# Kernel optimization log

Measured on AMD Instinct MI355X. Metric: run time of the kernel, lower is better.

Reference implementation:

```python
"""Hybrid decoder block: Hymba-style meta tokens, Conformer macaron SwiGLU FFNs, and a
Griffin-style gated parallel merge of two token mixers (Conformer convolution module and
S5 diagonal complex state-space layer).

Inputs:  x (BATCH, SEQ, D_MODEL) float32 plus learned parameters (per-layer tensors carry
         a leading DEPTH axis; meta tokens and final norm are shared).
Output:  (BATCH, SEQ, D_MODEL); the 16 meta-token positions are dropped.
All mixing is causal: the depthwise convolution is left-padded and the SSM is a forward scan.
"""
import math
import jax, jax.numpy as jnp
from jax import lax

D_MODEL = 1024
BATCH = 4
SEQ = 4096
DEPTH = 1

N_META = 16
D_FF = 2816
D_CONV = 512
CONV_WIDTH = 31
D_SSM = 512
SSM_GROUP = 16
N_SSM_GROUPS = D_SSM // SSM_GROUP
SSM_STATE = 64
N_BRANCHES = 2
D_IN = 2 * D_CONV + D_SSM + N_BRANCHES * D_MODEL
DT_MIN = 1e-3
DT_MAX = 1e-1
EPS = 1e-6


def rms_norm(x, g):
    xf = x.astype(jnp.float32)
    y = xf * lax.rsqrt(jnp.mean(xf * xf, axis=-1, keepdims=True) + EPS)
    return (y * g.astype(jnp.float32)).astype(x.dtype)


def swiglu_ffn(x, w1, w3, w2):
    return (jax.nn.silu(x @ w1) * (x @ w3)) @ w2


def conformer_conv_branch(a, dw, dw_b, ln_g, ln_b, w_proj):
    """a: (B, L, 2*D_CONV) pointwise-projected input -> (B, L, D_MODEL)."""
    v, g = jnp.split(a, 2, axis=-1)
    z = v * jax.nn.sigmoid(g)
    z = lax.conv_general_dilated(
        z, dw[:, None, :].astype(z.dtype), window_strides=(1,),
        padding=((CONV_WIDTH - 1, 0),),
        dimension_numbers=("NWC", "WIO", "NWC"),
        feature_group_count=D_CONV) + dw_b
    zf = z.astype(jnp.float32)
    mu = jnp.mean(zf, axis=-1, keepdims=True)
    var = jnp.mean(jnp.square(zf - mu), axis=-1, keepdims=True)
    zf = (zf - mu) * lax.rsqrt(var + EPS) * ln_g.astype(jnp.float32) + ln_b.astype(jnp.float32)
    z = jax.nn.silu(zf).astype(a.dtype)
    return z @ w_proj


def s5_branch(u, lam_re, lam_im, log_dt, b_re, b_im, c_re, c_im, d_skip, w_v, w_g):
    """u: (B, L, D_SSM) -> (B, L, D_MODEL). Grouped MIMO complex-diagonal SSM, ZOH, then GLU."""
    bsz, seq_len, _ = u.shape
    uf = u.astype(jnp.float32).reshape(bsz, seq_len, N_SSM_GROUPS, SSM_GROUP)
    lam = lax.complex(lam_re.astype(jnp.float32), lam_im.astype(jnp.float32))
    dt = jnp.exp(log_dt.astype(jnp.float32))[:, None]
    lam_bar = jnp.exp(lam * dt)
    b = lax.complex(b_re.astype(jnp.float32), b_im.astype(jnp.float32))
    b_bar = ((lam_bar - 1.0) / lam)[..., None] * b
    bu = jnp.einsum("blgh,gph->blgp", uf.astype(jnp.complex64), b_bar)
    a = jnp.broadcast_to(lam_bar, bu.shape)

    def combine(e1, e2):
        a1, s1 = e1
        a2, s2 = e2
        return a1 * a2, a2 * s1 + s2

    _, states = lax.associative_scan(combine, (a, bu), axis=1)
    c = lax.complex(c_re.astype(jnp.float32), c_im.astype(jnp.float32))
    y = jnp.einsum("blgp,ghp->blgh", states, c).real \
        + d_skip.astype(jnp.float32).reshape(N_SSM_GROUPS, SSM_GROUP) * uf
    y = jax.nn.gelu(y.reshape(bsz, seq_len, D_SSM)).astype(u.dtype)
    return (y @ w_v) * jax.nn.sigmoid(y @ w_g)


def setup_inputs(seed: int = 0) -> dict:
    key = jax.random.key(seed)
    ks = jax.random.split(key, 32)
    f32 = jnp.float32
    nrm = lambda k, shape, scale: jax.random.normal(k, shape, f32) * scale
    gain = lambda k, shape: 1.0 + 0.02 * jax.random.normal(k, shape, f32)
    G, P, H = N_SSM_GROUPS, SSM_STATE, SSM_GROUP
    n_idx = jnp.arange(P, dtype=f32)
    return {
        "x": nrm(ks[0], (BATCH, SEQ, D_MODEL), 1.0),
        "meta_tokens": nrm(ks[1], (N_META, D_MODEL), 1.0),
        "ffn1_norm": gain(ks[2], (DEPTH, D_MODEL)),
        "ffn1_w1": nrm(ks[3], (DEPTH, D_MODEL, D_FF), D_MODEL ** -0.5),
        "ffn1_w3": nrm(ks[4], (DEPTH, D_MODEL, D_FF), D_MODEL ** -0.5),
        "ffn1_w2": nrm(ks[5], (DEPTH, D_FF, D_MODEL), D_FF ** -0.5),
        "mix_norm": gain(ks[6], (DEPTH, D_MODEL)),
        "w_in": nrm(ks[7], (DEPTH, D_MODEL, D_IN), D_MODEL ** -0.5),
        "b_gate": nrm(ks[8], (DEPTH, N_BRANCHES * D_MODEL), 0.01),
        "conv_dw": nrm(ks[9], (DEPTH, CONV_WIDTH, D_CONV), CONV_WIDTH ** -0.5),
        "conv_dw_b": nrm(ks[10], (DEPTH, D_CONV), 0.01),
        "conv_ln_g": gain(ks[11], (DEPTH, D_CONV)),
        "conv_ln_b": nrm(ks[12], (DEPTH, D_CONV), 0.01),
        "conv_proj": nrm(ks[13], (DEPTH, D_CONV, D_MODEL), D_CONV ** -0.5),
        "ssm_lam_re": -0.5 + 0.01 * jax.random.normal(ks[14], (DEPTH, G, P), f32),
        "ssm_lam_im": math.pi * n_idx + 0.01 * jax.random.normal(ks[15], (DEPTH, G, P), f32),
        "ssm_log_dt": jax.random.uniform(ks[16], (DEPTH, G), f32,
                                         minval=math.log(DT_MIN), maxval=math.log(DT_MAX)),
        "ssm_b_re": nrm(ks[17], (DEPTH, G, P, H), (2.0 * H) ** -0.5),
        "ssm_b_im": nrm(ks[18], (DEPTH, G, P, H), (2.0 * H) ** -0.5),
        "ssm_c_re": nrm(ks[19], (DEPTH, G, H, P), (2.0 * P) ** -0.5),
        "ssm_c_im": nrm(ks[20], (DEPTH, G, H, P), (2.0 * P) ** -0.5),
        "ssm_d": nrm(ks[21], (DEPTH, D_SSM), 1.0),
        "ssm_w_v": nrm(ks[22], (DEPTH, D_SSM, D_MODEL), D_SSM ** -0.5),
        "ssm_w_g": nrm(ks[23], (DEPTH, D_SSM, D_MODEL), D_SSM ** -0.5),
        "w_out": nrm(ks[24], (DEPTH, D_MODEL, D_MODEL), D_MODEL ** -0.5),
        "ffn2_norm": gain(ks[25], (DEPTH, D_MODEL)),
        "ffn2_w1": nrm(ks[26], (DEPTH, D_MODEL, D_FF), D_MODEL ** -0.5),
        "ffn2_w3": nrm(ks[27], (DEPTH, D_MODEL, D_FF), D_MODEL ** -0.5),
        "ffn2_w2": nrm(ks[28], (DEPTH, D_FF, D_MODEL), D_FF ** -0.5),
        "final_norm": gain(ks[29], (D_MODEL,)),
    }


def reference(x, meta_tokens, ffn1_norm, ffn1_w1, ffn1_w3, ffn1_w2, mix_norm, w_in, b_gate,
              conv_dw, conv_dw_b, conv_ln_g, conv_ln_b, conv_proj,
              ssm_lam_re, ssm_lam_im, ssm_log_dt, ssm_b_re, ssm_b_im, ssm_c_re, ssm_c_im,
              ssm_d, ssm_w_v, ssm_w_g, w_out, ffn2_norm, ffn2_w1, ffn2_w3, ffn2_w2, final_norm):
    bsz = x.shape[0]
    meta = jnp.broadcast_to(meta_tokens[None].astype(x.dtype), (bsz, N_META, D_MODEL))
    h = jnp.concatenate([meta, x], axis=1)
    for l in range(DEPTH):
        h = h + 0.5 * swiglu_ffn(rms_norm(h, ffn1_norm[l]), ffn1_w1[l], ffn1_w3[l], ffn1_w2[l])
        u = rms_norm(h, mix_norm[l])
        proj = u @ w_in[l]
        conv_in, ssm_in, gate_in = jnp.split(proj, [2 * D_CONV, 2 * D_CONV + D_SSM], axis=-1)
        y_conv = conformer_conv_branch(conv_in, conv_dw[l], conv_dw_b[l], conv_ln_g[l],
                                       conv_ln_b[l], conv_proj[l])
        y_ssm = s5_branch(ssm_in, ssm_lam_re[l], ssm_lam_im[l], ssm_log_dt[l], ssm_b_re[l],
                          ssm_b_im[l], ssm_c_re[l], ssm_c_im[l], ssm_d[l], ssm_w_v[l], ssm_w_g[l])
        g_conv, g_ssm = jnp.split(jax.nn.sigmoid(gate_in + b_gate[l]), 2, axis=-1)
        h = h + (g_conv * y_conv + g_ssm * y_ssm) @ w_out[l]
        h = h + 0.5 * swiglu_ffn(rms_norm(h, ffn2_norm[l]), ffn2_w1[l], ffn2_w3[l], ffn2_w2[l])
    h = rms_norm(h, final_norm)
    return h[:, N_META:]
```

## Files before the change

### kernel.hip

```cpp
#include <hip/hip_runtime.h>
#include <cstdio>
#include <cstdint>

#ifndef MK_N_LAUNCHES
#define MK_N_LAUNCHES 1
#endif

__device__ __forceinline__ int lane_id_opaque() { int l; asm volatile("v_mbcnt_lo_u32_b32 %0, -1, 0\n\tv_mbcnt_hi_u32_b32 %0, -1, %0" : "=v"(l)); return l; }
namespace pg8 {
#define PG8_LAS __attribute__((address_space(3)))
typedef unsigned short bf16_t;
typedef short bf16x8 __attribute__((ext_vector_type(8)));
typedef float f32x4 __attribute__((ext_vector_type(4)));
typedef unsigned u32x4 __attribute__((ext_vector_type(4)));
constexpr int BM = 256, BK = 64, HALF = 128, HTB = HALF * BK * 2, STAGE_BYTES = 8 * HTB, NXCD = 8;

__host__ __device__ __forceinline__ int lds_byte(int r, int c) { const int st = (r >> 4) * 2 + (c >> 5), rr = r & 15, cc = c & 31, ob = rr * 64 + cc * 2; return st * 1024 + (ob ^ (((ob >> 9) & 1) << 5)); }
__host__ __device__ __forceinline__ void stage_rc(int b, int& R, int& C) { const int st = b / 1024, sb = b % 1024, swz = sb ^ (((sb >> 9) & 1) << 5); R = (st >> 1) * 16 + swz / 64; C = (st & 1) * 32 + (swz % 64) / 2; }
__host__ __device__ __forceinline__ int perm32(int rho) { const int n = rho >> 4, i = rho & 15; return 8 * (i >> 2) + 4 * n + (i & 3); }

struct Unit { int pm, pn, kind; const char* A; const char* B; };
struct Gemm { int lda, ldb, K; };

__device__ __forceinline__ bool static_tile(int i, int G, int c, int nM, int nN, int WGM  , int& pm, int& pn) {
    const int nwg = nM * nN; const long L = (long)i * G + c; if (L >= nwg) return false;
    int wgid = (int)L; { const int q = nwg / NXCD, r = nwg % NXCD, xcd = wgid % NXCD, off = wgid / NXCD; wgid = (xcd < r ? xcd * (q + 1) : r * (q + 1) + (xcd - r) * q) + off; }
    const int nig = WGM * nN, gid = wgid / nig, fm = gid * WGM, gsz = (nM - fm) < WGM ? (nM - fm) : WGM;
    pm = fm + ((wgid % nig) % gsz); pn = (wgid % nig) / gsz; return true;
}
struct GridOrder {
    int nM, nN, G, c; const char* A; const char* B; size_t tA, tB; int wgm;
    __device__ __forceinline__ bool next(int i, Unit& u) const { int pm, pn; if (!static_tile(i, G, c, nM, nN, wgm, pm, pn)) return false; u.pm = pm; u.pn = pn; u.kind = 0; u.A = A + (size_t)pm * tA; u.B = B + (size_t)pn * tB; return true; }
    __device__ __forceinline__ void a_ready(const Unit&) const {}
    __device__ __forceinline__ void done(const Unit&) const {}
};

__device__ __forceinline__ unsigned cvt_pk_bf16(float lo, float hi) { unsigned r; asm volatile("v_cvt_pk_bf16_f32 %0, %1, %2" : "=v"(r) : "v"(lo), "v"(hi)); return r; }

template <class Epi, class Sched>
__device__ __forceinline__ void gemm_phase(PG8_LAS unsigned char* lds, const int wid  , const Gemm g, const Sched& S, const Epi& E) {
    const int lane = lane_id_opaque(), tid = wid * 64 + lane, wr = wid >> 2, wc = wid & 3, fr = lane & 15, fq = lane >> 4;
    const int K = g.K, nt = K / BK;
    unsigned voffA[2], voffB[2];
#pragma unroll
    for (int i = 0; i < 2; ++i) { int R, C; stage_rc(tid * 16 + i * 8192, R, C); const int Rb = (R & ~31) + perm32(R & 31);
        voffA[i] = (unsigned)(R * g.lda + C) * 2u; voffB[i] = (unsigned)(Rb * g.ldb + C) * 2u; }
    const size_t kstep = (size_t)(BK * 2);
    const size_t hstepA = (size_t)HALF * g.lda * 2, hstepB = (size_t)HALF * g.ldb * 2;
    const unsigned ldsw = (unsigned)wid * 1024u;
    const int aoff = lds_byte(wr * 64 + fr, fq * 8), boff = lds_byte(wc * 32 + fr, fq * 8);
#define PG8_SA(b, h) (((b) * 2 + (h)) * HTB)
#define PG8_SB(b, h) ((4 + (b) * 2 + (h)) * HTB)
#define PG8_STAGE(bufoff, gbase, voff) do { _Pragma("unroll") for (int _i = 0; _i < 2; ++_i) \
        __builtin_amdgcn_global_load_lds((const unsigned*)((const char*)(gbase) + (voff)[_i]), (PG8_LAS unsigned*)(lds + (bufoff) + ldsw + _i * 8192), 16, 0, 0); } while (0)
#define PG8_LDA(dst, b, h) do { _Pragma("unroll") for (int m = 0; m < 4; ++m) _Pragma("unroll") for (int k = 0; k < 2; ++k) dst[m][k] = *(const PG8_LAS bf16x8*)(lds + PG8_SA(b, h) + aoff + m * 2048 + k * 1024); } while (0)
#define PG8_LDB(dst, b, h) do { _Pragma("unroll") for (int n = 0; n < 2; ++n) _Pragma("unroll") for (int k = 0; k < 2; ++k) dst[n][k] = *(const PG8_LAS bf16x8*)(lds + PG8_SB(b, h) + boff + n * 2048 + k * 1024); } while (0)
#define PG8_MMA(ai, bj, At, Bt) do { __builtin_amdgcn_s_setprio(1); _Pragma("unroll") for (int m = 0; m < 4; ++m) _Pragma("unroll") for (int n = 0; n < 2; ++n) _Pragma("unroll") for (int k = 0; k < 2; ++k) \
        acc[ai][bj][m][n] = __builtin_amdgcn_mfma_f32_16x16x32_bf16(Bt[n][k], At[m][k], acc[ai][bj][m][n], 0, 0, 0); __builtin_amdgcn_s_setprio(0); } while (0)
#define PG8_WAIT_V(n) asm volatile("s_waitcnt vmcnt(" #n ")" ::: "memory")
#define PG8_WAIT_L(n) asm volatile("s_waitcnt lgkmcnt(" #n ")" ::: "memory")
#define PG8_BAR __builtin_amdgcn_s_barrier()
#define PG8_SCHED __builtin_amdgcn_sched_barrier(0)
    Unit cur, nxt; int ui = 0;
    if (!S.next(0, cur)) return;
    f32x4 acc[2][2][4][2];
#pragma unroll
    for (int a = 0; a < 2; ++a)
#pragma unroll
        for (int b = 0; b < 2; ++b)
#pragma unroll
            for (int m = 0; m < 4; ++m)
#pragma unroll
                for (int n = 0; n < 2; ++n) acc[a][b][m][n] = (f32x4){0.f, 0.f, 0.f, 0.f};
    bf16x8 At[4][2], B0[2][2], B1[2][2];
    const char* cA = cur.A; const char* cB = cur.B;
    S.a_ready(cur);
    PG8_STAGE(PG8_SB(0, 0), cB, voffB); PG8_STAGE(PG8_SB(0, 1), cB + hstepB, voffB); PG8_STAGE(PG8_SA(0, 0), cA, voffA); PG8_STAGE(PG8_SA(0, 1), cA + hstepA, voffA);
    if (wr == 1) PG8_BAR;
    PG8_WAIT_V(2); PG8_BAR;
    PG8_STAGE(PG8_SB(1, 0), cB + kstep, voffB); PG8_STAGE(PG8_SA(1, 0), cA + kstep, voffA); PG8_STAGE(PG8_SB(1, 1), cB + hstepB + kstep, voffB);
    PG8_WAIT_V(6); PG8_BAR;
    for (;;) {
        const bool has_next = S.next(ui + 1, nxt);
        const char* nA = has_next ? nxt.A : cA; const char* nB = has_next ? nxt.B : cB;
        for (int t = 0; t < nt; t += 2) {
            const bool last = (t == nt - 2);
            const char* a1 = cA + (size_t)(t + 1) * kstep;
            const char* a2 = last ? nA : cA + (size_t)(t + 2) * kstep; const char* b2 = last ? nB : cB + (size_t)(t + 2) * kstep;
            const char* a3 = a2 + kstep; const char* b3 = b2 + kstep;
            if (last && has_next) S.a_ready(nxt);
            PG8_LDB(B0, 0, 0); PG8_LDB(B1, 0, 1); PG8_SCHED; PG8_LDA(At, 0, 0); PG8_STAGE(PG8_SA(1, 1), a1 + hstepA, voffA);
            PG8_WAIT_V(8); PG8_WAIT_L(0); PG8_BAR; PG8_MMA(0, 0, At, B0); PG8_MMA(0, 1, At, B1); PG8_BAR; PG8_SCHED;
            PG8_LDA(At, 0, 1); PG8_STAGE(PG8_SB(0, 0), b2, voffB); PG8_STAGE(PG8_SB(0, 1), b2 + hstepB, voffB); PG8_STAGE(PG8_SA(0, 0), a2, voffA);
            PG8_WAIT_V(8); PG8_WAIT_L(0); PG8_BAR; PG8_MMA(1, 0, At, B0); PG8_MMA(1, 1, At, B1); PG8_BAR; PG8_SCHED;
            PG8_LDB(B0, 1, 0); PG8_LDB(B1, 1, 1); PG8_SCHED; PG8_LDA(At, 1, 0); PG8_STAGE(PG8_SA(0, 1), a2 + hstepA, voffA);
            PG8_WAIT_V(8); PG8_WAIT_L(0); PG8_BAR; PG8_MMA(0, 0, At, B0); PG8_MMA(0, 1, At, B1); PG8_BAR; PG8_SCHED;
            PG8_LDA(At, 1, 1); PG8_STAGE(PG8_SB(1, 0), b3, voffB); PG8_STAGE(PG8_SB(1, 1), b3 + hstepB, voffB); PG8_STAGE(PG8_SA(1, 0), a3, voffA);
            PG8_WAIT_V(8); PG8_WAIT_L(0); PG8_BAR; PG8_MMA(1, 0, At, B0); PG8_MMA(1, 1, At, B1); PG8_BAR; PG8_SCHED;
        }
        if (wr == 0) PG8_BAR;
        E(acc, cur, wr, wc); S.done(cur);
        if (!has_next) break;
#pragma unroll
        for (int a = 0; a < 2; ++a)
#pragma unroll
            for (int b = 0; b < 2; ++b)
#pragma unroll
                for (int m = 0; m < 4; ++m)
#pragma unroll
                    for (int n = 0; n < 2; ++n) acc[a][b][m][n] = (f32x4){0.f, 0.f, 0.f, 0.f};
        cur = nxt; cA = nA; cB = nB; ++ui;
        if (wr == 1) PG8_BAR;
    }
    PG8_WAIT_V(0);
    PG8_BAR;
#undef PG8_SA
#undef PG8_SB
#undef PG8_STAGE
#undef PG8_LDA
#undef PG8_LDB
#undef PG8_MMA
#undef PG8_WAIT_V
#undef PG8_WAIT_L
#undef PG8_BAR
#undef PG8_SCHED
}
}

constexpr int NWAVES = 8;
constexpr int D = 1024, BATCH = 4, SEQ = 4096, NMETA = 16, DFF = 2816, DCONV = 512, CWID = 31, DSSM = 512, HG = 16, NG = 32, PS = 64;
constexpr int DIN = 2 * DCONV + DSSM + 2 * D;
constexpr int M = BATCH * SEQ;
constexpr int NCH = M / 16;
constexpr int UXK = 384;
constexpr float EPS = 1e-6f;
constexpr int PER_PHASE = 10;
#ifndef W_UP
#define W_UP 4
#endif
#ifndef W_DN
#define W_DN 8
#endif
#ifndef W_IN
#define W_IN 4
#endif
#ifndef W_MG
#define W_MG 4
#endif
#ifndef W_OUT
#define W_OUT 4
#endif
constexpr int N_LAUNCHES = MK_N_LAUNCHES;

constexpr size_t MiB = 1u << 20;
constexpr size_t WS_CTL = 0, CTL_ZERO_BYTES = 1 * MiB;
constexpr size_t WS_BS2 = 1 * MiB;
constexpr size_t WS_WSI = 7 * MiB;
constexpr size_t WS_SMALL = 9 * MiB;
constexpr size_t WS_LAMC = WS_SMALL;
constexpr size_t WS_SMETA = WS_SMALL + 16384;
constexpr size_t WS_SS0 = WS_SMALL + 32768;
constexpr size_t WS_HIDM = WS_SMALL + 32768 + 4 * 65536;
constexpr size_t WS_H1M = WS_HIDM + 16 * DFF * 4;
constexpr size_t WS_W13A = 11 * MiB, WS_W2A = 22 * MiB, WS_WIN = 28 * MiB, WS_WCAT = 35 * MiB, WS_WOUT = 38 * MiB, WS_W13B = 40 * MiB, WS_W2B = 51 * MiB;
constexpr size_t WS_AB = 57 * MiB;
constexpr size_t WS_H1 = 89 * MiB;
constexpr size_t WS_HID = 153 * MiB;
constexpr size_t WS_Z = WS_HID;
constexpr size_t WS_UX = WS_HID + 17 * MiB;
constexpr size_t WS_ZC = WS_HID + 42 * MiB;
constexpr size_t WS_Y = WS_HID + 58 * MiB;
constexpr size_t WS_MC = WS_HID;
constexpr size_t WS_S = WS_HID + 74 * MiB;
constexpr size_t WS_END = 256 * MiB;
static_assert(WS_H1M + 16 * D * 4 <= WS_W13A, "small tables");
static_assert(WS_W2B + (size_t)D * DFF * 2 <= WS_AB && WS_AB + (size_t)M * D * 2 <= WS_H1 && WS_H1 + (size_t)M * D * 4 <= WS_HID, "ws map 1");
static_assert(WS_Z + (size_t)(M + 16) * DCONV * 2 <= WS_UX && WS_UX + (size_t)NG * (NCH + 1) * UXK * 2 <= WS_ZC && WS_ZC + (size_t)M * DCONV * 2 <= WS_Y && WS_Y + (size_t)M * DSSM * 2 <= WS_S, "ws map 2");
static_assert(WS_MC + (size_t)M * D * 2 <= WS_ZC, "MC overlay");
// ... 79 lines not shown
            const unsigned og = xb_add(&bar[XB_TOP], 1u);
            const unsigned tg = og / nx;
            if (og + 1u == (tg + 1u) * nx) xb_add(&bar[XB_TOPGEN], 1u);
            else XB_SPIN(xb_ld(&bar[XB_TOPGEN]) == tg, bar);
            __builtin_amdgcn_fence(__ATOMIC_ACQUIRE, "agent");
            xb_add(&bar[XB_XGEN(b.x)], 1u);
            asm volatile("s_waitcnt vmcnt(0)" ::: "memory");
        } else {
            XB_SPIN(xb_ld(&bar[XB_XGEN(b.x)]) == gen, bar);
            __builtin_amdgcn_fence(__ATOMIC_ACQUIRE, "agent");
            asm volatile("s_waitcnt vmcnt(0)" ::: "memory");
        }
    }
    __syncthreads();
}

struct Args { const float* in[30]; float* out; unsigned char* ws; int ph_lo, ph_hi, li, pad; };
struct Frame {
    LAS unsigned char* lds; volatile LAS unsigned* MISC; gu32* ctl;
    int tid, lane, wave, vcu, G;
    float* out; unsigned char* ws;
};
enum { I_X = 0, I_META, I_F1N, I_F1W1, I_F1W3, I_F1W2, I_MIXN, I_WIN, I_BGATE, I_DW, I_DWB, I_LNG, I_LNB, I_CPROJ, I_LRE, I_LIM, I_LDT, I_BRE, I_BIM, I_CRE, I_CIM, I_SD, I_WV, I_WG, I_WOUT, I_F2N, I_F2W1, I_F2W3, I_F2W2, I_FINN };

constexpr int CW_TKT = 32768;
__device__ __forceinline__ int wg_ticket(Frame& F, int k) {
    __syncthreads();
    if (F.tid == 0) F.MISC[16] = __hip_atomic_fetch_add((unsigned*)(F.ctl + CW_TKT + 64 * k), 1u, __ATOMIC_RELAXED, __HIP_MEMORY_SCOPE_AGENT);
    __syncthreads();
    return (int)F.MISC[16];
}
constexpr int CW_MBD = 49152;
__device__ __forceinline__ void wait_mbd(Frame& F) {
    if (F.wave == 0) { unsigned* p = (unsigned*)(F.ctl + CW_MBD); unsigned sp = 0;
        while ((unsigned)__builtin_amdgcn_readfirstlane((int)__hip_atomic_load(p, __ATOMIC_RELAXED, __HIP_MEMORY_SCOPE_AGENT)) < 64u) { __builtin_amdgcn_s_sleep(2); if (++sp > (1u << 22)) break; }
        __builtin_amdgcn_fence(__ATOMIC_ACQUIRE, "agent"); asm volatile("s_waitcnt vmcnt(0)" ::: "memory"); }
    __syncthreads();
}
using pg8::Unit; using pg8::cvt_pk_bf16;
__device__ __forceinline__ v4u pack8(const f32x4 a, const f32x4 b) { v4u w; w.x = cvt_pk_bf16(a[0], a[1]); w.y = cvt_pk_bf16(a[2], a[3]); w.z = cvt_pk_bf16(b[0], b[1]); w.w = cvt_pk_bf16(b[2], b[3]); return w; }
__device__ __forceinline__ void unpack8(const v4u w, float (&o)[8]) { o[0] = bf2f(w.x & 0xffffu); o[1] = bf2f(w.x >> 16); o[2] = bf2f(w.y & 0xffffu); o[3] = bf2f(w.y >> 16); o[4] = bf2f(w.z & 0xffffu); o[5] = bf2f(w.z >> 16); o[6] = bf2f(w.w & 0xffffu); o[7] = bf2f(w.w >> 16); }
__device__ __forceinline__ float rs_from(float ss) { return __builtin_amdgcn_rsqf(ss * (1.0f / D) + EPS); }
__device__ __forceinline__ void load_rs8(const float* SS, int row0, float (&rs)[8]) {
#pragma unroll
    for (int i = 0; i < 8; ++i) rs[i] = SS[row0 + (i >> 2) * 128 + (i & 3) * 16];
#pragma unroll
    for (int i = 0; i < 8; ++i) rs[i] = rs_from(rs[i]);
}

struct EpiSwiglu {
    bf16* HID; const float* SS;
    __device__ __forceinline__ void operator()(const f32x4 (&acc)[2][2][4][2], const Unit& u, int wr, int wc) const {
        const int lane_ = lane_id_opaque(), fr = lane_ & 15, fq = lane_ >> 4;
        const int row0 = u.pm * 256 + wr * 64 + fr, col0 = u.pn * 128 + wc * 32 + 8 * fq;
        float rsv[8]; load_rs8(SS, row0, rsv);
#pragma unroll
        for (int ai = 0; ai < 2; ++ai)
#pragma unroll
            for (int m = 0; m < 4; ++m) { const int row = row0 + ai * 128 + m * 16; const float rs = rsv[ai * 4 + m];
                f32x4 o0, o1;
#pragma unroll
                for (int j = 0; j < 4; ++j) { o0[j] = fsilu(acc[ai][0][m][0][j] * rs) * (acc[ai][1][m][0][j] * rs); o1[j] = fsilu(acc[ai][0][m][1][j] * rs) * (acc[ai][1][m][1][j] * rs); }
                *(v4u*)(HID + (size_t)row * DFF + col0) = pack8(o0, o1); }
    }
};
template <bool RBF16> struct EpiResid {
    const void* R; bf16* OB; float* SS; float alpha;
    __device__ __forceinline__ void operator()(const f32x4 (&acc)[2][2][4][2], const Unit& u, int wr, int wc) const {
        const int lane_ = lane_id_opaque(), fr = lane_ & 15, fq = lane_ >> 4;
        const int row0 = u.pm * 256 + wr * 64 + fr, col0 = u.pn * 256 + wc * 32 + 8 * fq;
#pragma unroll
        for (int ai = 0; ai < 2; ++ai) {
            f32x4 r[4][2][2];
#pragma unroll
            for (int m = 0; m < 4; ++m)
#pragma unroll
                for (int bj = 0; bj < 2; ++bj) { const size_t off = (size_t)(row0 + ai * 128 + m * 16) * D + col0 + bj * 128;
                    if (RBF16) { const v4u w = *(const v4u*)((const bf16*)R + off); r[m][bj][0] = __builtin_bit_cast(f32x4, w); }
                    else { r[m][bj][0] = *(const f32x4*)((const float*)R + off); r[m][bj][1] = *(const f32x4*)((const float*)R + off + 4); } }
#pragma unroll
            for (int m = 0; m < 4; ++m) { const int row = row0 + ai * 128 + m * 16; float ss = 0.f;
#pragma unroll
                for (int bj = 0; bj < 2; ++bj) { const size_t off = (size_t)row * D + col0 + bj * 128; f32x4 r0, r1;
                    if (RBF16) { float t[8]; unpack8(__builtin_bit_cast(v4u, r[m][bj][0]), t); r0 = (f32x4){t[0], t[1], t[2], t[3]}; r1 = (f32x4){t[4], t[5], t[6], t[7]}; }
                    else { r0 = r[m][bj][0]; r1 = r[m][bj][1]; }
                    const f32x4 o0 = r0 + acc[ai][bj][m][0] * alpha, o1 = r1 + acc[ai][bj][m][1] * alpha;
                    *(v4u*)(OB + off) = pack8(o0, o1);
                    ss += (o0[0] * o0[0] + o0[1] * o0[1]) + (o0[2] * o0[2] + o0[3] * o0[3]) + (o1[0] * o1[0] + o1[1] * o1[1]) + (o1[2] * o1[2] + o1[3] * o1[3]); }
                ss += __shfl_xor(ss, 16); ss += __shfl_xor(ss, 32);
                if (fq == 0) atomicAdd(SS + row, ss); }
            asm volatile("" ::: "memory"); }
    }
};
struct EpiFinal {
    const bf16* R; float* OUT; float* SS; unsigned* cnt; const float* gain; float alpha;
    __device__ __forceinline__ void operator()(f32x4 (&acc)[2][2][4][2], const Unit& u, int wr, int wc) const {
        const int lane_ = lane_id_opaque(), fr = lane_ & 15, fq = lane_ >> 4;
        const int row0 = u.pm * 256 + wr * 64 + fr, col0 = u.pn * 256 + wc * 32 + 8 * fq;
#pragma unroll
        for (int ai = 0; ai < 2; ++ai) {
            v4u r[4][2];
#pragma unroll
            for (int m = 0; m < 4; ++m)
#pragma unroll
                for (int bj = 0; bj < 2; ++bj) r[m][bj] = *(const v4u*)(R + (size_t)(row0 + ai * 128 + m * 16) * D + col0 + bj * 128);
#pragma unroll
            for (int m = 0; m < 4; ++m) { const int row = row0 + ai * 128 + m * 16; float ss = 0.f;
#pragma unroll
                for (int bj = 0; bj < 2; ++bj) { float t[8]; unpack8(r[m][bj], t);
                    const f32x4 o0 = (f32x4){t[0], t[1], t[2], t[3]} + acc[ai][bj][m][0] * alpha, o1 = (f32x4){t[4], t[5], t[6], t[7]} + acc[ai][bj][m][1] * alpha;
                    acc[ai][bj][m][0] = o0; acc[ai][bj][m][1] = o1;
                    ss += (o0[0] * o0[0] + o0[1] * o0[1]) + (o0[2] * o0[2] + o0[3] * o0[3]) + (o1[0] * o1[0] + o1[1] * o1[1]) + (o1[2] * o1[2] + o1[3] * o1[3]); }
                ss += __shfl_xor(ss, 16); ss += __shfl_xor(ss, 32);
                if (fq == 0) atomicAdd(SS + row, ss); }
            asm volatile("" ::: "memory"); }
        asm volatile("s_waitcnt vmcnt(0)" ::: "memory");
// ... 68 lines not shown
                    uw[m][bj] = *(const v4u*)(UX + ((size_t)(g * (NCH + 1) + b * 256 + r) * UXK + tt * 16 + h0)); }
#pragma unroll
            for (int m = 0; m < 4; ++m) { const int r = ai * 128 + wr * 64 + m * 16 + fr;
#pragma unroll
                for (int bj = 0; bj < 2; ++bj) { const int tt = 8 * bj + 2 * wc + (fq >> 1);
                    float uu[8]; unpack8(uw[m][bj], uu);
                    f32x4 o0, o1;
#pragma unroll
                    for (int j = 0; j < 4; ++j) { o0[j] = fgelu_tanh(acc[ai][bj][m][0][j] + d0[j] * uu[j]); o1[j] = fgelu_tanh(acc[ai][bj][m][1][j] + d1[j] * uu[4 + j]); }
                    *(v4u*)(Y + ((size_t)(b * SEQ + r * 16 + tt) * DSSM + g * 16 + h0)) = pack8(o0, o1); } }
            asm volatile("" ::: "memory"); }
    }
};
struct EpiMerge {
    const bf16* G; bf16* MC; bf16* MG;
    __device__ __forceinline__ void operator()(const f32x4 (&acc)[2][2][4][2], const Unit& u, int wr, int wc) const {
        const int lane_ = lane_id_opaque(), fr = lane_ & 15, fq = lane_ >> 4;
        const int row0 = u.pm * 256 + wr * 64 + fr;
        if (u.kind == 0) {
#pragma unroll
            for (int ai = 0; ai < 2; ++ai) {
                v4u gw[4][2];
#pragma unroll
                for (int m = 0; m < 4; ++m)
#pragma unroll
                    for (int bj = 0; bj < 2; ++bj) gw[m][bj] = *(const v4u*)(G + (size_t)(row0 + ai * 128 + m * 16) * 2048 + u.pn * 256 + bj * 128 + wc * 32 + 8 * fq);
#pragma unroll
                for (int m = 0; m < 4; ++m) { const int row = row0 + ai * 128 + m * 16;
#pragma unroll
                    for (int bj = 0; bj < 2; ++bj) { const int c = u.pn * 256 + bj * 128 + wc * 32 + 8 * fq;
                        float gg[8]; unpack8(gw[m][bj], gg); f32x4 o0, o1;
#pragma unroll
                        for (int j = 0; j < 4; ++j) { o0[j] = gg[j] * acc[ai][bj][m][0][j]; o1[j] = gg[4 + j] * acc[ai][bj][m][1][j]; }
                        *(v4u*)(MC + (size_t)row * D + c) = pack8(o0, o1); } }
                asm volatile("" ::: "memory"); }
        } else {
            const int c = u.pn * 256 + (u.kind - 1) * 128 + wc * 32 + 8 * fq;
#pragma unroll
            for (int ai = 0; ai < 2; ++ai) {
                v4u gw[4], mw[4];
#pragma unroll
                for (int m = 0; m < 4; ++m) { const int row = row0 + ai * 128 + m * 16; gw[m] = *(const v4u*)(G + (size_t)row * 2048 + D + c); mw[m] = *(const v4u*)(MC + (size_t)row * D + c); }
#pragma unroll
                for (int m = 0; m < 4; ++m) { const int row = row0 + ai * 128 + m * 16;
                    float gg[8], mc[8]; unpack8(gw[m], gg); unpack8(mw[m], mc); f32x4 o0, o1;
#pragma unroll
                    for (int j = 0; j < 4; ++j) { o0[j] = mc[j] + gg[j] * (acc[ai][0][m][0][j] * fsigmoid(acc[ai][1][m][0][j])); o1[j] = mc[4 + j] + gg[4 + j] * (acc[ai][0][m][1][j] * fsigmoid(acc[ai][1][m][1][j])); }
                    *(v4u*)(MG + (size_t)row * D + c) = pack8(o0, o1); }
                asm volatile("" ::: "memory"); }
        }
    }
};
struct SsmOrder {
    int G, c; const char* UX; const char* BS2;
    __device__ __forceinline__ bool next(int i, Unit& u) const { const int L = i * G + c; if (L >= BATCH * NG) return false; const int b = L / NG, g = L % NG; u.pm = b; u.pn = g; u.kind = 0;
        u.A = UX + ((size_t)(g * (NCH + 1) + b * 256) * UXK) * 2; u.B = BS2 + (size_t)g * 256 * UXK * 2; return true; }
    __device__ __forceinline__ void a_ready(const Unit&) const {}
    __device__ __forceinline__ void done(const Unit&) const {}
};
struct MergeOrder {
    int G, c; const char* ZC; const char* Y; const char* WCAT;
    __device__ __forceinline__ bool next(int i, Unit& u) const { int pm, pn; const int su = i / 3, k = i - 3 * su; if (!pg8::static_tile(su, G, c, M / 256, D / 256, W_MG, pm, pn)) return false; u.pm = pm; u.pn = pn; u.kind = k;
        u.A = (k == 0 ? ZC : Y) + (size_t)pm * 256 * 512 * 2; u.B = WCAT + (size_t)(k == 0 ? pn * 256 : 1024 + (2 * pn + k - 1) * 256) * 512 * 2; return true; }
    __device__ __forceinline__ void a_ready(const Unit&) const {}
    __device__ __forceinline__ void done(const Unit& u) const { if (u.kind == 0) asm volatile("s_waitcnt vmcnt(0)" ::: "memory"); }
};

__device__ __forceinline__ void p0_transpose_item(const float* W, int K, int N, bf16* WT, const float* gain, LAS float* scr, int k0, int n0, int drow0, int lane) {
    float v[32];
    const float* src = W + (size_t)(k0 + (lane >> 5)) * N + n0 + (lane & 31);
#pragma unroll
    for (int i = 0; i < 32; ++i) v[i] = src[(size_t)(2 * i) * N];
#pragma unroll
    for (int i = 0; i < 32; ++i) scr[(2 * i + (lane >> 5)) * 33 + (lane & 31)] = v[i];
    LDS_WAIT(); asm volatile("" ::: "memory");
    const int c = lane & 7;
    f32x4 g0 = (f32x4){1.f, 1.f, 1.f, 1.f}, g1 = g0; if (gain) { g0 = *(const f32x4*)(gain + k0 + 8 * c); g1 = *(const f32x4*)(gain + k0 + 8 * c + 4); }
#pragma unroll
    for (int j = 0; j < 4; ++j) { const int n = (lane >> 3) + 8 * j; const LAS float* s = scr + (8 * c) * 33 + n;
        v4u o; o.x = pk2(s[0 * 33] * g0[0], s[1 * 33] * g0[1]); o.y = pk2(s[2 * 33] * g0[2], s[3 * 33] * g0[3]); o.z = pk2(s[4 * 33] * g1[0], s[5 * 33] * g1[1]); o.w = pk2(s[6 * 33] * g1[2], s[7 * 33] * g1[3]);
        *(GAS v4u*)(WT + (size_t)(drow0 + n) * K + k0 + 8 * c) = o; }
    LDS_WAIT(); asm volatile("" ::: "memory");
}
__device__ __forceinline__ int glu_row(int n) { return 256 * (n >> 7) + (n & 127); }

constexpr int I_UP = (D / 64) * (DFF / 32), I_DN = (DFF / 64) * (D / 32), I_INP = (D / 64) * (DIN / 32), I_CP = (DCONV / 64) * (D / 32), I_WO = (D / 64) * (D / 32);
constexpr int T_W13A = 2 * I_UP, T_W2A = T_W13A + I_DN, T_WIN = T_W2A + I_INP, T_WCAT = T_WIN + 3 * I_CP, T_WOUT = T_WCAT + I_WO, T_W13B = T_WOUT + 2 * I_UP, T_W2B = T_W13B + I_DN;
__device__ __forceinline__ void weight_item(const Args& args, unsigned char* ws, LAS float* scr, int it, int lane) {
    if (it < T_W13A || (it >= T_WOUT && it < T_W13B)) { const bool second = it >= T_WOUT; int r = it - (second ? T_WOUT : 0); const int which = r / I_UP; r -= which * I_UP; const int nblk = DFF / 32, k0 = 64 * (r / nblk), n0 = 32 * (r % nblk);
        const float* W = second ? (which ? args.in[I_F2W3] : args.in[I_F2W1]) : (which ? args.in[I_F1W3] : args.in[I_F1W1]);
        p0_transpose_item(W, D, DFF, (bf16*)(ws + (second ? WS_W13B : WS_W13A)), second ? args.in[I_F2N] : args.in[I_F1N], scr, k0, n0, glu_row(n0) + which * 128, lane); return; }
    if (it < T_W2A || it >= T_W13B) { const bool second = it >= T_W13B; const int r = it - (second ? T_W13B : T_W13A); const int nblk = D / 32, k0 = 64 * (r / nblk), n0 = 32 * (r % nblk);
        p0_transpose_item(second ? args.in[I_F2W2] : args.in[I_F1W2], DFF, D, (bf16*)(ws + (second ? WS_W2B : WS_W2A)), nullptr, scr, k0, n0, n0, lane); return; }
    if (it < T_WIN) { const int r = it - T_W2A; const int nblk = DIN / 32, k0 = 64 * (r / nblk), n0 = 32 * (r % nblk);
        const int dr = n0 < 512 ? glu_row(n0) : n0 < 1024 ? glu_row(n0 - 512) + 128 : n0;
        p0_transpose_item(args.in[I_WIN], D, DIN, (bf16*)(ws + WS_WIN), args.in[I_MIXN], scr, k0, n0, dr, lane); return; }
    if (it < T_WCAT) { int r = it - T_WIN; const int which = r / I_CP; r -= which * I_CP; const int nblk = D / 32, k0 = 64 * (r / nblk), n0 = 32 * (r % nblk);
        const int dr = which == 0 ? n0 : 1024 + glu_row(n0) + (which == 2 ? 128 : 0);
        p0_transpose_item(which == 0 ? args.in[I_CPROJ] : which == 1 ? args.in[I_WV] : args.in[I_WG], DCONV, D, (bf16*)(ws + WS_WCAT), nullptr, scr, k0, n0, dr, lane); return; }
    { const int r = it - T_WCAT; const int nblk = D / 32, k0 = 64 * (r / nblk), n0 = 32 * (r % nblk); p0_transpose_item(args.in[I_WOUT], D, D, (bf16*)(ws + WS_WOUT), nullptr, scr, k0, n0, n0, lane); }
}

__device__ __forceinline__ void ssm_prep_job(Frame& F, const Args& args, int g) {
    LAS f32x2* lamP = (LAS f32x2*)(F.lds + RING_OFF);
    LAS f32x2* Bb = lamP + 17 * 64;
    LAS f32x2* Cc = Bb + 64 * 16;
    LAS float* Kk = (LAS float*)(Cc + 16 * 64);
    const float* lam_re = args.in[I_LRE]; const float* lam_im = args.in[I_LIM]; const float* log_dt = args.in[I_LDT];
    const float* b_re = args.in[I_BRE]; const float* b_im = args.in[I_BIM]; const float* c_re = args.in[I_CRE]; const float* c_im = args.in[I_CIM];
    const int tid = F.tid;
    const float dt = expf(log_dt[g]);
    if (tid < 64) { const int p = tid; const float a = lam_re[g * PS + p] * dt, bb = lam_im[g * PS + p] * dt, ea = expf(a), sb = sinf(bb), cb = cosf(bb);
        const float lx = ea * cb, ly = ea * sb; float px = 1.f, py = 0.f;
        for (int k = 0; k <= 16; ++k) { lamP[k * 64 + p] = (f32x2){px, py}; const float nx = px * lx - py * ly, ny = px * ly + py * lx; px = nx; py = ny; } }
    for (int i = tid; i < 1024; i += 512) { const int p = i >> 4;
// ... 236 lines not shown
    }
    SEAM(1);
    if (IN(2)) {
        pg8::Gemm g{DFF, DFF, DFF}; pg8::GridOrder S{M / 256, D / 256, F.G, bx, (const char*)HID, (const char*)W2A, (size_t)256 * DFF * 2, (size_t)256 * DFF * 2, W_DN};
        EpiResid<true> E{AB, H1B, SS1, 0.5f};
        pg8::gemm_phase(F.lds + RING_OFF, F.wave, g, S, E);
    }
    SEAM(2);
    if (IN(3)) {
        pg8::Gemm g{D, D, D}; pg8::GridOrder S{M / 256, DIN / 256, F.G, bx, (const char*)H1B, (const char*)WIN, (size_t)256 * D * 2, (size_t)256 * D * 2, W_IN};
        EpiMix E{SS1, Zb, UXb, Gb, args.in[I_BGATE]};
        pg8::gemm_phase(F.lds + RING_OFF, F.wave, g, S, E);
        F.lane = lane_id_opaque(); F.tid = F.wave * 64 + F.lane;
        for (;;) { int j = wg_ticket(F, 1);
            if (j < 64) { float* hm = H1M; const float* mt = args.in[I_META]; const int c0 = 16 * j;
                meta_job<1, false>(F, HIDM, DFF, W2A + (size_t)c0 * DFF, nullptr, [=](int r, int jj, float a, float) { __hip_atomic_store(hm + r * D + c0 + jj, mt[r * D + c0 + jj] + 0.5f * a, __ATOMIC_RELAXED, __HIP_MEMORY_SCOPE_AGENT); });
                if (F.tid == 0) __hip_atomic_fetch_add((unsigned*)(F.ctl + CW_MBD), 1u, __ATOMIC_RELAXED, __HIP_MEMORY_SCOPE_AGENT);
                continue; }
            j -= 64;
            if (j < 64) wait_mbd(F);
            if (j < 32) { bf16* zz = Zb; const int c0 = 16 * j; const bf16* b0 = WIN + (size_t)glu_row(c0) * D;
                meta_job<2, true>(F, H1M, D, b0, b0 + (size_t)128 * D, [=](int r, int jj, float a, float b) { zz[(size_t)(M + r) * DCONV + c0 + jj] = (bf16)f2bf(a * fsigmoid(b)); }); continue; }
            if (j < 64) { bf16* ux = UXb; const int gg = j - 32;
                meta_job<1, true>(F, H1M, D, WIN + (size_t)(1024 + 16 * gg) * D, nullptr, [=](int r, int jj, float a, float) { ux[(size_t)(gg * (NCH + 1) + NCH) * UXK + r * 16 + jj] = (bf16)f2bf(a); }); continue; }
            const int tj = j - 64; if (tj >= (T_W2B - T_WIN) / 16) break;
            LAS float* scr = (LAS float*)(F.lds + RING_OFF + F.wave * 16384);
            weight_item(args, ws, scr, T_WIN + 16 * tj + F.wave, F.lane); weight_item(args, ws, scr, T_WIN + 16 * tj + 8 + F.wave, F.lane);
        }
    }
    SEAM(3);
    if (IN(4)) {
        if (bx < BATCH * NG) {
            ssm_pre_job(F, bx / NG, bx % NG);
            pg8::Gemm g{UXK, UXK, UXK}; SsmOrder S{1 << 20, bx, (const char*)UXb, (const char*)(ws + WS_BS2)};
            EpiSsmY E{UXb, args.in[I_SD], Yb};
            pg8::gemm_phase(F.lds + RING_OFF, F.wave, g, S, E);
        }
        else conv_worker(F, args, bx - BATCH * NG);
    }
    SEAM(4);
    if (IN(6)) {
        pg8::Gemm g{512, 512, 512}; MergeOrder S{F.G, bx, (const char*)ZCb, (const char*)Yb, (const char*)WCAT};
        EpiMerge E{Gb, MCb, AB};
        pg8::gemm_phase(F.lds + RING_OFF, F.wave, g, S, E);
    }
    SEAM(6);
    if (IN(7)) {
        pg8::Gemm g{D, D, D}; pg8::GridOrder S{M / 256, D / 256, F.G, bx, (const char*)AB, (const char*)WOUT, (size_t)256 * D * 2, (size_t)256 * D * 2, W_OUT};
        EpiResid<true> E{H1B, H2B, SS2, 1.0f};
        pg8::gemm_phase(F.lds + RING_OFF, F.wave, g, S, E);
    }
    SEAM(7);
    if (IN(8)) {
        pg8::Gemm g{D, D, D}; pg8::GridOrder S{M / 256, 2 * DFF / 256, F.G, bx, (const char*)H2B, (const char*)W13B, (size_t)256 * D * 2, (size_t)256 * D * 2, W_UP};
        EpiSwiglu E{HID, SS2};
        pg8::gemm_phase(F.lds + RING_OFF, F.wave, g, S, E);
    }
    SEAM(8);
    if (IN(9)) {
        pg8::Gemm g{DFF, DFF, DFF}; pg8::GridOrder S{M / 256, D / 256, F.G, bx, (const char*)HID, (const char*)W2B, (size_t)256 * DFF * 2, (size_t)256 * DFF * 2, W_DN};
        EpiFinal E{H2B, F.out, SS3, (unsigned*)(F.ctl + CW_FIN), args.in[I_FINN], 0.5f};
        pg8::gemm_phase(F.lds + RING_OFF, F.wave, g, S, E);
    }
#undef IN
#undef SEAM
}

extern "C" void kernel_launch(void* const* d_in, const int* in_sizes, int n_in, void* d_out, int out_size, void* d_ws, size_t ws_size, hipStream_t stream) {
    static int grid = 0;
    if (grid == 0) {
        if (n_in != 30 || in_sizes[0] != M * D || out_size != M * D || ws_size < WS_END) { fprintf(stderr, "kernel_launch: unexpected problem shape (n_in %d, in0 %d, out %d, ws %zu); nothing launched\n", n_in, n_in > 0 ? in_sizes[0] : -1, out_size, ws_size); grid = -1; return; }
        int dev = 0, cus = 0, per_cu = 0;
        if (hipGetDevice(&dev) != hipSuccess || hipDeviceGetAttribute(&cus, hipDeviceAttributeMultiprocessorCount, dev) != hipSuccess) { grid = -1; return; }
        if (hipFuncSetAttribute((const void*)hyb_fwd, hipFuncAttributeMaxDynamicSharedMemorySize, LDS_BYTES) != hipSuccess) { fprintf(stderr, "kernel_launch: hipFuncSetAttribute failed\n"); grid = -1; return; }
        if (hipOccupancyMaxActiveBlocksPerMultiprocessor(&per_cu, (const void*)hyb_fwd, NWAVES * 64, LDS_BYTES) != hipSuccess || per_cu < 1)
            fprintf(stderr, "kernel_launch: note: occupancy query reports %d workgroups per CU\n", per_cu);
        (void)hipGetLastError();
        grid = cus;
    }
    if (grid < 0) return;
    if (hipMemsetAsync((char*)d_ws + WS_CTL, 0, CTL_ZERO_BYTES, stream) != hipSuccess) { fprintf(stderr, "kernel_launch: hipMemsetAsync failed\n"); return; }
    Args a{};
    for (int i = 0; i < 30; ++i) a.in[i] = (const float*)d_in[i];
    a.out = (float*)d_out; a.ws = (unsigned char*)d_ws;
    for (int li = 0; li < N_LAUNCHES; ++li) {
        a.ph_lo = (N_LAUNCHES == PER_PHASE) ? li : 0; a.ph_hi = (N_LAUNCHES == PER_PHASE) ? li + 1 : PER_PHASE; a.li = li;
        hipLaunchKernelGGL(hyb_fwd, dim3(grid), dim3(NWAVES * 64), LDS_BYTES, stream, a);
        const hipError_t le = hipPeekAtLastError();
        if (le != hipSuccess) { fprintf(stderr, "kernel_launch: launch %d failed: %s\n", li, hipGetErrorName(le)); break; }
    }
}
```

Measured before the change: 812.6 us.

## Split tail wave of FFN2 up-projection into half-M units for balance

Schedules the FFN2 up-projection GEMM so that all but the last two column tiles run as full 256-row tiles. The remaining tiles are split into 128-row half units, distributed one per workgroup. Half units skip half of the MFMA work and write only their rows in the SwiGLU epilogue. This targets the partially filled final wave of tiles. It hardcodes a 256-workgroup grid, and half units still stage the full A tile.

```diff
diff --git a/kernel.hip b/kernel.hip
--- a/kernel.hip
+++ b/kernel.hip
@@ -19,7 +19,7 @@
 __host__ __device__ __forceinline__ void stage_rc(int b, int& R, int& C) { const int st = b / 1024, sb = b % 1024, swz = sb ^ (((sb >> 9) & 1) << 5); R = (st >> 1) * 16 + swz / 64; C = (st & 1) * 32 + (swz % 64) / 2; }
 __host__ __device__ __forceinline__ int perm32(int rho) { const int n = rho >> 4, i = rho & 15; return 8 * (i >> 2) + 4 * n + (i & 3); }
 
-struct Unit { int pm, pn, kind; const char* A; const char* B; };
+struct Unit { int pm, pn, kind, half; const char* A; const char* B; };
 struct Gemm { int lda, ldb, K; };
 
 __device__ __forceinline__ bool static_tile(int i, int G, int c, int nM, int nN, int WGM  , int& pm, int& pn) {
@@ -29,8 +29,21 @@
     pm = fm + ((wgid % nig) % gsz); pn = (wgid % nig) / gsz; return true;
 }
 struct GridOrder {
+    static constexpr bool kHalf = false;
     int nM, nN, G, c; const char* A; const char* B; size_t tA, tB; int wgm;
-    __device__ __forceinline__ bool next(int i, Unit& u) const { int pm, pn; if (!static_tile(i, G, c, nM, nN, wgm, pm, pn)) return false; u.pm = pm; u.pn = pn; u.kind = 0; u.A = A + (size_t)pm * tA; u.B = B + (size_t)pn * tB; return true; }
+    __device__ __forceinline__ bool next(int i, Unit& u) const { int pm, pn; if (!static_tile(i, G, c, nM, nN, wgm, pm, pn)) return false; u.pm = pm; u.pn = pn; u.kind = 0; u.half = 0; u.A = A + (size_t)pm * tA; u.B = B + (size_t)pn * tB; return true; }
+    __device__ __forceinline__ void a_ready(const Unit&) const {}
+    __device__ __forceinline__ void done(const Unit&) const {}
+};
+
+struct TailOrder {
+    static constexpr bool kHalf = true;
+    int nM, nNf, G, c; const char* A; const char* B; size_t tA, tB; int wgm;
+    __device__ __forceinline__ bool next(int i, Unit& u) const { const int nfr = nM * nNf / G;
+        if (i < nfr) { int pm, pn; static_tile(i, G, c, nM, nNf, wgm, pm, pn); u.pm = pm; u.pn = pn; u.kind = 0; u.half = 0; u.A = A + (size_t)pm * tA; u.B = B + (size_t)pn * tB; return true; }
+        if (i > nfr) return false;
+        const int x = c & 7, r = c >> 3, t = r >> 1, h = r & 1; u.pm = 8 * x + (t & 7); u.pn = nNf + (t >> 3); u.kind = h; u.half = 1;
+        u.A = A + (size_t)u.pm * tA + (size_t)h * (tA / 2); u.B = B + (size_t)u.pn * tB; return true; }
     __device__ __forceinline__ void a_ready(const Unit&) const {}
     __device__ __forceinline__ void done(const Unit&) const {}
 };
@@ -61,6 +74,22 @@
 #define PG8_WAIT_L(n) asm volatile("s_waitcnt lgkmcnt(" #n ")" ::: "memory")
 #define PG8_BAR __builtin_amdgcn_s_barrier()
 #define PG8_SCHED __builtin_amdgcn_sched_barrier(0)
+#define PG8_KLOOP(FULL) \
+        for (int t = 0; t < nt; t += 2) { \
+            const bool last = (t == nt - 2); \
+            const char* a1 = cA + (size_t)(t + 1) * kstep; \
+            const char* a2 = last ? nA : cA + (size_t)(t + 2) * kstep; const char* b2 = last ? nB : cB + (size_t)(t + 2) * kstep; \
+            const char* a3 = a2 + kstep; const char* b3 = b2 + kstep; \
+            if (last && has_next) S.a_ready(nxt); \
+            PG8_LDB(B0, 0, 0); PG8_LDB(B1, 0, 1); PG8_SCHED; PG8_LDA(At, 0, 0); PG8_STAGE(PG8_SA(1, 1), a1 + hstepA, voffA); \
+            PG8_WAIT_V(8); PG8_WAIT_L(0); PG8_BAR; PG8_MMA(0, 0, At, B0); PG8_MMA(0, 1, At, B1); PG8_BAR; PG8_SCHED; \
+            if (FULL) PG8_LDA(At, 0, 1); PG8_STAGE(PG8_SB(0, 0), b2, voffB); PG8_STAGE(PG8_SB(0, 1), b2 + hstepB, voffB); PG8_STAGE(PG8_SA(0, 0), a2, voffA); \
+            PG8_WAIT_V(8); PG8_WAIT_L(0); PG8_BAR; if (FULL) { PG8_MMA(1, 0, At, B0); PG8_MMA(1, 1, At, B1); } PG8_BAR; PG8_SCHED; \
+            PG8_LDB(B0, 1, 0); PG8_LDB(B1, 1, 1); PG8_SCHED; PG8_LDA(At, 1, 0); PG8_STAGE(PG8_SA(0, 1), a2 + hstepA, voffA); \
+            PG8_WAIT_V(8); PG8_WAIT_L(0); PG8_BAR; PG8_MMA(0, 0, At, B0); PG8_MMA(0, 1, At, B1); PG8_BAR; PG8_SCHED; \
+            if (FULL) PG8_LDA(At, 1, 1); PG8_STAGE(PG8_SB(1, 0), b3, voffB); PG8_STAGE(PG8_SB(1, 1), b3 + hstepB, voffB); PG8_STAGE(PG8_SA(1, 0), a3, voffA); \
+            PG8_WAIT_V(8); PG8_WAIT_L(0); PG8_BAR; if (FULL) { PG8_MMA(1, 0, At, B0); PG8_MMA(1, 1, At, B1); } PG8_BAR; PG8_SCHED; \
+        }
     Unit cur, nxt; int ui = 0;
     if (!S.next(0, cur)) return;
     f32x4 acc[2][2][4][2];
@@ -83,21 +112,7 @@
     for (;;) {
         const bool has_next = S.next(ui + 1, nxt);
         const char* nA = has_next ? nxt.A : cA; const char* nB = has_next ? nxt.B : cB;
-        for (int t = 0; t < nt; t += 2) {
-            const bool last = (t == nt - 2);
-            const char* a1 = cA + (size_t)(t + 1) * kstep;
-            const char* a2 = last ? nA : cA + (size_t)(t + 2) * kstep; const char* b2 = last ? nB : cB + (size_t)(t + 2) * kstep;
-            const char* a3 = a2 + kstep; const char* b3 = b2 + kstep;
-            if (last && has_next) S.a_ready(nxt);
-            PG8_LDB(B0, 0, 0); PG8_LDB(B1, 0, 1); PG8_SCHED; PG8_LDA(At, 0, 0); PG8_STAGE(PG8_SA(1, 1), a1 + hstepA, voffA);
-            PG8_WAIT_V(8); PG8_WAIT_L(0); PG8_BAR; PG8_MMA(0, 0, At, B0); PG8_MMA(0, 1, At, B1); PG8_BAR; PG8_SCHED;
-            PG8_LDA(At, 0, 1); PG8_STAGE(PG8_SB(0, 0), b2, voffB); PG8_STAGE(PG8_SB(0, 1), b2 + hstepB, voffB); PG8_STAGE(PG8_SA(0, 0), a2, voffA);
-            PG8_WAIT_V(8); PG8_WAIT_L(0); PG8_BAR; PG8_MMA(1, 0, At, B0); PG8_MMA(1, 1, At, B1); PG8_BAR; PG8_SCHED;
-            PG8_LDB(B0, 1, 0); PG8_LDB(B1, 1, 1); PG8_SCHED; PG8_LDA(At, 1, 0); PG8_STAGE(PG8_SA(0, 1), a2 + hstepA, voffA);
-            PG8_WAIT_V(8); PG8_WAIT_L(0); PG8_BAR; PG8_MMA(0, 0, At, B0); PG8_MMA(0, 1, At, B1); PG8_BAR; PG8_SCHED;
-            PG8_LDA(At, 1, 1); PG8_STAGE(PG8_SB(1, 0), b3, voffB); PG8_STAGE(PG8_SB(1, 1), b3 + hstepB, voffB); PG8_STAGE(PG8_SA(1, 0), a3, voffA);
-            PG8_WAIT_V(8); PG8_WAIT_L(0); PG8_BAR; PG8_MMA(1, 0, At, B0); PG8_MMA(1, 1, At, B1); PG8_BAR; PG8_SCHED;
-        }
+        if (Sched::kHalf && cur.half) { PG8_KLOOP(0) } else { PG8_KLOOP(1) }
         if (wr == 0) PG8_BAR;
         E(acc, cur, wr, wc); S.done(cur);
         if (!has_next) break;
@@ -124,6 +139,7 @@
 #undef PG8_WAIT_L
 #undef PG8_BAR
 #undef PG8_SCHED
+#undef PG8_KLOOP
 }
 }
 
@@ -309,16 +325,16 @@
     bf16* HID; const float* SS;
     __device__ __forceinline__ void operator()(const f32x4 (&acc)[2][2][4][2], const Unit& u, int wr, int wc) const {
         const int lane_ = lane_id_opaque(), fr = lane_ & 15, fq = lane_ >> 4;
-        const int row0 = u.pm * 256 + wr * 64 + fr, col0 = u.pn * 128 + wc * 32 + 8 * fq;
+        const int row0 = u.pm * 256 + (u.half ? u.kind * 128 : 0) + wr * 64 + fr, col0 = u.pn * 128 + wc * 32 + 8 * fq;
         float rsv[8]; load_rs8(SS, row0, rsv);
 #pragma unroll
-        for (int ai = 0; ai < 2; ++ai)
+        for (int ai = 0; ai < 2; ++ai) { if (u.half && ai == 1) break;
 #pragma unroll
             for (int m = 0; m < 4; ++m) { const int row = row0 + ai * 128 + m * 16; const float rs = rsv[ai * 4 + m];
                 f32x4 o0, o1;
 #pragma unroll
                 for (int j = 0; j < 4; ++j) { o0[j] = fsilu(acc[ai][0][m][0][j] * rs) * (acc[ai][1][m][0][j] * rs); o1[j] = fsilu(acc[ai][0][m][1][j] * rs) * (acc[ai][1][m][1][j] * rs); }
-                *(v4u*)(HID + (size_t)row * DFF + col0) = pack8(o0, o1); }
+                *(v4u*)(HID + (size_t)row * DFF + col0) = pack8(o0, o1); } }
     }
 };
 template <bool RBF16> struct EpiResid {
@@ -493,15 +509,17 @@
     }
 };
 struct SsmOrder {
+    static constexpr bool kHalf = false;
     int G, c; const char* UX; const char* BS2;
-    __device__ __forceinline__ bool next(int i, Unit& u) const { const int L = i * G + c; if (L >= BATCH * NG) return false; const int b = L / NG, g = L % NG; u.pm = b; u.pn = g; u.kind = 0;
+    __device__ __forceinline__ bool next(int i, Unit& u) const { const int L = i * G + c; if (L >= BATCH * NG) return false; const int b = L / NG, g = L % NG; u.pm = b; u.pn = g; u.kind = 0; u.half = 0;
         u.A = UX + ((size_t)(g * (NCH + 1) + b * 256) * UXK) * 2; u.B = BS2 + (size_t)g * 256 * UXK * 2; return true; }
     __device__ __forceinline__ void a_ready(const Unit&) const {}
     __device__ __forceinline__ void done(const Unit&) const {}
 };
 struct MergeOrder {
+    static constexpr bool kHalf = false;
     int G, c; const char* ZC; const char* Y; const char* WCAT;
-    __device__ __forceinline__ bool next(int i, Unit& u) const { int pm, pn; const int su = i / 3, k = i - 3 * su; if (!pg8::static_tile(su, G, c, M / 256, D / 256, W_MG, pm, pn)) return false; u.pm = pm; u.pn = pn; u.kind = k;
+    __device__ __forceinline__ bool next(int i, Unit& u) const { int pm, pn; const int su = i / 3, k = i - 3 * su; if (!pg8::static_tile(su, G, c, M / 256, D / 256, W_MG, pm, pn)) return false; u.pm = pm; u.pn = pn; u.kind = k; u.half = 0;
         u.A = (k == 0 ? ZC : Y) + (size_t)pm * 256 * 512 * 2; u.B = WCAT + (size_t)(k == 0 ? pn * 256 : 1024 + (2 * pn + k - 1) * 256) * 512 * 2; return true; }
     __device__ __forceinline__ void a_ready(const Unit&) const {}
     __device__ __forceinline__ void done(const Unit& u) const { if (u.kind == 0) asm volatile("s_waitcnt vmcnt(0)" ::: "memory"); }
@@ -844,7 +862,7 @@
     }
     SEAM(7);
     if (IN(8)) {
-        pg8::Gemm g{D, D, D}; pg8::GridOrder S{M / 256, 2 * DFF / 256, F.G, bx, (const char*)H2B, (const char*)W13B, (size_t)256 * D * 2, (size_t)256 * D * 2, W_UP};
+        pg8::Gemm g{D, D, D}; pg8::TailOrder S{M / 256, 2 * DFF / 256 - 2, F.G, bx, (const char*)H2B, (const char*)W13B, (size_t)256 * D * 2, (size_t)256 * D * 2, W_UP};
         EpiSwiglu E{HID, SS2};
         pg8::gemm_phase(F.lds + RING_OFF, F.wave, g, S, E);
     }
@@ -868,7 +886,8 @@
         if (hipOccupancyMaxActiveBlocksPerMultiprocessor(&per_cu, (const void*)hyb_fwd, NWAVES * 64, LDS_BYTES) != hipSuccess || per_cu < 1)
             fprintf(stderr, "kernel_launch: note: occupancy query reports %d workgroups per CU\n", per_cu);
         (void)hipGetLastError();
-        grid = cus;
+        grid = cus > 256 ? 256 : cus;
+        if (grid != 256) fprintf(stderr, "kernel_launch: %d CUs reported; this kernel's phase program needs a 256-workgroup grid\n", cus);
     }
     if (grid < 0) return;
     if (hipMemsetAsync((char*)d_ws + WS_CTL, 0, CTL_ZERO_BYTES, stream) != hipSuccess) { fprintf(stderr, "kernel_launch: hipMemsetAsync failed\n"); return; }
```

New measurement: 815.5 us. Within noise of the previous version (+0.4%).
